# Kernel tuning notes

Hardware: AMD Instinct MI355X
Metric: run time of the kernel (lower is better)

## Reference

```python
import math
import numpy as np
import jax, jax.numpy as jnp
from jax import lax

D_MODEL = 1024
BATCH = 16
SEQ = 256
DEPTH = 2
DEC_BATCH = 2
DEC_SEQ = 1024
PAST_LEN = 512

GRID_W = 64
Q_BLOCK = 128
EPS = 1e-6
ROPE_BASE = 10000.0

MLA_HEADS = 8
MLA_Q_RANK = 256
MLA_KV_RANK = 128
MLA_NOPE = 64
MLA_ROPE = 32
MLA_V = 64
MLA_QK = MLA_NOPE + MLA_ROPE
RET_HEADS = 4
RET_DK = 64
RET_DV = 128
RET_CHUNK = 64
DIFF_HEADS = 4
DIFF_DH = 64
DIFF_W = DIFF_HEADS * 2 * DIFF_DH
RWKV_HEADS = 8
RWKV_HS = 64
RWKV_W = RWKV_HEADS * RWKV_HS
RWKV_W_LORA = 64
RWKV_A_LORA = 64
RWKV_G_LORA = 128
D_FF = 2816

EVEN_SIZES = (MLA_Q_RANK, MLA_KV_RANK, MLA_ROPE, RET_HEADS * RET_DK, RET_HEADS * RET_DK, RET_HEADS * RET_DV, RET_HEADS * RET_DV)
EVEN_IN = sum(EVEN_SIZES)
RWKV_SIZES = (RWKV_W, RWKV_W, RWKV_W, RWKV_W_LORA, RWKV_W_LORA, RWKV_A_LORA, RWKV_A_LORA, RWKV_G_LORA)
RWKV_IN = sum(RWKV_SIZES)
ODD_SIZES = (DIFF_W, DIFF_W, DIFF_W, RWKV_IN)
ODD_IN = sum(ODD_SIZES)


def rms_norm(x, g):
    xf = x.astype(jnp.float32)
    y = xf * lax.rsqrt(jnp.mean(jnp.square(xf), axis=-1, keepdims=True) + EPS)
    return (y * g.astype(jnp.float32)).astype(x.dtype)


def split_cols(x, sizes):
    idx = np.cumsum(sizes)[:-1].tolist()
    return jnp.split(x, idx, axis=-1)


def modulation(cond, ada_w, ada_b):
    m = (jax.nn.silu(cond) @ ada_w + ada_b)[:, None, :]
    return jnp.split(m, 6, axis=-1)


def axial_rope(row, col, rot_dim):
    n_freq = rot_dim // 4
    inv = ROPE_BASE ** (-jnp.arange(n_freq, dtype=jnp.float32) / n_freq)
    ang = jnp.concatenate([row.astype(jnp.float32)[:, None] * inv, col.astype(jnp.float32)[:, None] * inv], -1)
    return jnp.cos(ang), jnp.sin(ang)


def apply_rope(x, cos, sin):
    shape = (x.shape[1],) + (1,) * (x.ndim - 3) + (cos.shape[-1],)
    cos, sin = cos.reshape(shape), sin.reshape(shape)
    xf = x.astype(jnp.float32)
    x1, x2 = xf[..., 0::2], xf[..., 1::2]
    out = jnp.stack([x1 * cos - x2 * sin, x1 * sin + x2 * cos], -1).reshape(x.shape)
    return out.astype(x.dtype)


def rope_tail(x, cos, sin):
    r = 2 * cos.shape[-1]
    return jnp.concatenate([x[..., :-r], apply_rope(x[..., -r:], cos, sin)], -1)


def centred_neighbours(x):
    xp = jnp.pad(x, ((0, 0), (1, 1), (0, 0)))
    return 0.5 * (xp[:, :-2] + xp[:, 2:])


def dwconv3(x, w, b):
    xp = jnp.pad(x, ((0, 0), (1, 1), (0, 0)))
    return xp[:, :-2] * w[0] + x * w[1] + xp[:, 2:] * w[2] + b


def attend_blocks(q, k, v):
    b, nq, h, dq = q.shape
    nb = nq // Q_BLOCK
    scale = dq ** -0.5
    qb = jnp.moveaxis(q.reshape(b, nb, Q_BLOCK, h, dq), 1, 0)

    def one_block(qi):
        s = jnp.einsum('bqhd,bkhd->bhqk', qi, k).astype(jnp.float32) * scale
        p = jax.nn.softmax(s, axis=-1).astype(v.dtype)
        return jnp.einsum('bhqk,bkhe->bqhe', p, v)

    o = lax.map(one_block, qb)
    return jnp.moveaxis(o, 0, 1).reshape(b, nq, h, v.shape[-1])


def diff_attend_blocks(q, k, v, lam):
    b, nq, h, _, d = q.shape
    nb = nq // Q_BLOCK
    scale = d ** -0.5
    qb = jnp.moveaxis(q.reshape(b, nb, Q_BLOCK, h, 2, d), 1, 0)

    def one_block(qi):
        s = jnp.einsum('bqhcd,bkhcd->bchqk', qi, k).astype(jnp.float32) * scale
        p = jax.nn.softmax(s, axis=-1)
        w = (p[:, 0] - lam * p[:, 1]).astype(v.dtype)
        return jnp.einsum('bhqk,bkhe->bqhe', w, v)

    o = lax.map(one_block, qb)
    return jnp.moveaxis(o, 0, 1).reshape(b, nq, h, v.shape[-1])


def retention_chunks(q, k, v, log_g, s0):
    b, n, h, _ = q.shape
    dv = v.shape[-1]
    nc = n // RET_CHUNK

    def chunks(t):
        return jnp.moveaxis(t.astype(jnp.float32).reshape(b, nc, RET_CHUNK, h, t.shape[-1]), 1, 0)

    pos = jnp.arange(RET_CHUNK, dtype=jnp.float32)
    diff = pos[:, None] - pos[None, :]
    intra = jnp.where(diff >= 0, jnp.exp(log_g[:, None, None] * jnp.maximum(diff, 0.0)), 0.0)
    q_dec = jnp.exp(log_g[None, :] * (pos[:, None] + 1.0))
    k_dec = jnp.exp(log_g[None, :] * (RET_CHUNK - 1.0 - pos[:, None]))
    c_dec = jnp.exp(log_g * RET_CHUNK)

    def step(state, inp):
        qc, kc, vc = inp
        scores = jnp.einsum('bihd,bjhd->bhij', qc, kc) * intra
        o = jnp.einsum('bhij,bjhe->bihe', scores, vc) + jnp.einsum('bihd,bhde->bihe', qc * q_dec[:, :, None], state)
        state = state * c_dec[:, None, None] + jnp.einsum('bjhd,bjhe->bhde', kc * k_dec[:, :, None], vc)
        return state, o

    state, o = lax.scan(step, s0.astype(jnp.float32), (chunks(q), chunks(k), chunks(v)))
    return jnp.moveaxis(o, 0, 1).reshape(b, n, h, dv), state


def retention_bidir(q, k, v, decay_logit, s0f, s0b):
    log_g = -jax.nn.softplus(-decay_logit.astype(jnp.float32))
    o_f, s_f = retention_chunks(q, k, v, log_g[0], s0f)
    o_b, s_b = retention_chunks(q[:, ::-1], k[:, ::-1], v[:, ::-1], log_g[1], s0b)
    return o_f + o_b[:, ::-1], s_f, s_b


def rwkv7_scan(r, decay, k, v, kk, a, s0):
    def step(state, inp):
        r_t, w_t, k_t, v_t, kk_t, a_t = inp
        sa = jnp.einsum('bhvk,bhk->bhv', state, kk_t)
        state = (state * w_t[:, :, None, :] - sa[..., None] * (kk_t * a_t)[:, :, None, :]
                 + v_t[..., None] * k_t[:, :, None, :])
        return state, jnp.einsum('bhvk,bhk->bhv', state, r_t)

    xs = tuple(jnp.moveaxis(t, 1, 0) for t in (r, decay, k, v, kk, a))
    state, y = lax.scan(step, s0.astype(jnp.float32), xs)
    return jnp.moveaxis(y, 0, 1), state


def rwkv_inputs(p, mu, w0, w_up, a0, a_up, g_up, k_k, k_a):
    b, n, _ = p.shape
    p = p + (centred_neighbours(p) - p) * mu
    r, k, v, wdf, wdb, adf, adb, gd = split_cols(p, RWKV_SIZES)
    hs = (b, n, RWKV_HEADS, RWKV_HS)
    r, k, v = (t.astype(jnp.float32).reshape(hs) for t in (r, k, v))
    kk = k * k_k.reshape(RWKV_HEADS, RWKV_HS)
    kk = kk * lax.rsqrt(jnp.sum(kk * kk, axis=-1, keepdims=True) + EPS)
    g = jax.nn.sigmoid(gd) @ g_up
    dirs = []
    for d, (wd, ad) in enumerate(((wdf, adf), (wdb, adb))):
        pre = (w0[d] + jnp.tanh(wd) @ w_up[d]).astype(jnp.float32)
        decay = jnp.exp(-jnp.exp(-jax.nn.softplus(-pre) - 0.5)).reshape(hs)
        a = jax.nn.sigmoid((a0[d] + ad @ a_up[d]).astype(jnp.float32)).reshape(hs)
        k_d = k * (1.0 + (a - 1.0) * k_a.reshape(RWKV_HEADS, RWKV_HS))
        dirs.append((decay, a, k_d))
    return r, v, kk, g, dirs


def rwkv_mix(rw, s0f, s0b, r_k, gn):
    r, v, kk, g, dirs = rw
    (w_f, a_f, k_f), (w_b, a_b, k_b) = dirs
    b, n = r.shape[:2]
    y_f, s_f = rwkv7_scan(r, w_f, k_f, v, kk, a_f, s0f)
    y_b, s_b = rwkv7_scan(r[:, ::-1], w_b[:, ::-1], k_b[:, ::-1], v[:, ::-1], kk[:, ::-1], a_b[:, ::-1], s0b)
    y = rms_norm(y_f + y_b[:, ::-1], gn.reshape(RWKV_HEADS, RWKV_HS))
    bonus = (jnp.sum(r * k_f * r_k, -1, keepdims=True) + jnp.sum(r * k_b * r_k, -1, keepdims=True)) * v
    return (y + bonus).reshape(b, n, RWKV_W) * g, s_f, s_b


def mla_keys_values(ckv, krope, w_ukv, kn):
    b, n, _ = ckv.shape
    kv = (ckv @ w_ukv).reshape(b, n, MLA_HEADS, MLA_NOPE + MLA_V)
    k_nope, v = kv[..., :MLA_NOPE], kv[..., MLA_NOPE:]
    k_rope = jnp.broadcast_to(krope[:, :, None, :], (b, n, MLA_HEADS, MLA_ROPE))
    return rms_norm(jnp.concatenate([k_nope, k_rope], -1), kn), v


def even_inputs(h, pe):
    w_in, q_norm, kv_norm, w_uq, w_ukv, qn, kn = pe[:7]
    b, n, _ = h.shape
    cq, ckv, krope, rq, rk, rv, rg = split_cols(h @ w_in, EVEN_SIZES)
    q = rms_norm((rms_norm(cq, q_norm) @ w_uq).reshape(b, n, MLA_HEADS, MLA_QK), qn)
    ckv = rms_norm(ckv, kv_norm)
    k, v = mla_keys_values(ckv, krope, w_ukv, kn)
    rq = rq.reshape(b, n, RET_HEADS, RET_DK)
    rk = rk.reshape(b, n, RET_HEADS, RET_DK) * (RET_DK ** -0.5)
    rv = rv.reshape(b, n, RET_HEADS, RET_DV)
    return q, k, v, ckv, krope, rq, rk, rv, rg


def even_output(mla_o, ret_o, rg, ret_gn, dtype):
    b, n = mla_o.shape[:2]
    ret = jax.nn.silu(rg) * rms_norm(ret_o, ret_gn.reshape(RET_HEADS, RET_DV)).reshape(b, n, -1)
    return jnp.concatenate([mla_o.reshape(b, n, -1).astype(dtype), ret.astype(dtype)], -1)


def even_context(h, pe):
    q, k, v, ckv, krope, rq, rk, rv, rg = even_inputs(h, pe)
    mla_o = attend_blocks(q, k, v)
    s0 = jnp.zeros((h.shape[0], RET_HEADS, RET_DK, RET_DV), jnp.float32)
    ret_o, s_f, s_b = retention_bidir(rq, rk, rv, pe[7], s0, s0)
    out = even_output(mla_o, ret_o, rg, pe[8], h.dtype)
    return out, ckv, krope, jnp.stack([s_f, s_b], 1).astype(h.dtype)


def even_latent(h, ckv_c, krope_c, st, pe, cos, sin):
    q, k, v, _, _, rq, rk, rv, rg = even_inputs(h, pe)
    q, k = rope_tail(q, cos, sin), rope_tail(k, cos, sin)
    k_c, v_c = mla_keys_values(ckv_c, krope_c, pe[4], pe[6])
    mla_o = attend_blocks(q, jnp.concatenate([k, k_c], 1), jnp.concatenate([v, v_c], 1))
    ret_o, _, _ = retention_bidir(rq, rk, rv, pe[7], st[:, 0], st[:, 1])
    return even_output(mla_o, ret_o, rg, pe[8], h.dtype)


def odd_inputs(h, po):
    w_in, qn, kn = po[:3]
    b, n, _ = h.shape
    dq, dk, dv, p = split_cols(h @ w_in, ODD_SIZES)
    q = rms_norm(dq.reshape(b, n, DIFF_HEADS, 2, DIFF_DH), qn)
    k = rms_norm(dk.reshape(b, n, DIFF_HEADS, 2, DIFF_DH), kn)
    v = dv.reshape(b, n, DIFF_HEADS, 2 * DIFF_DH)
    rw = rwkv_inputs(p, *po[5:13])
# ... rest of the reference not shown
```

## Files before the change

### kernel.hip

```cpp
#include <hip/hip_runtime.h>
#include <cstdio>
#include <cstdint>

#define LAS __attribute__((address_space(3)))
typedef unsigned short bf16_t;
typedef short bf16x8 __attribute__((ext_vector_type(8)));
typedef short bf16x4 __attribute__((ext_vector_type(4)));
typedef float f32x4 __attribute__((ext_vector_type(4)));
typedef float f32x2 __attribute__((ext_vector_type(2)));
typedef unsigned u32x2 __attribute__((ext_vector_type(2)));
typedef unsigned u32x4 __attribute__((ext_vector_type(4)));

#define REP_MASK 0u
#define ATT_REP 0
#define SCAN_REP 0
#ifndef CHUNKED_SCAN
#define CHUNKED_SCAN 1
#endif
#ifndef ONE_LAUNCH
#define ONE_LAUNCH 1
#endif

constexpr int NTHREADS = 512;
constexpr int LDS_BYTES = 144 * 1024;
// ... 1319 lines not shown
            const f32x4 v0 = SHIFT4(1024 + lane * 8), v1 = SHIFT4(1024 + lane * 8 + 4);
            *(f32x4*)(VV + o) = v0; *(f32x4*)(VV + o + 4) = v1;
            const f32x4 kk0 = k0 * *(const f32x4*)(p.in(39) + lane * 8), kk1 = k1 * *(const f32x4*)(p.in(39) + lane * 8 + 4);
            float ss = (kk0[0] * kk0[0] + kk0[1] * kk0[1]) + (kk0[2] * kk0[2] + kk0[3] * kk0[3]) + (kk1[0] * kk1[0] + kk1[1] * kk1[1]) + (kk1[2] * kk1[2] + kk1[3] * kk1[3]);
            ss = oct_sum(ss);
            const float rn = rsqrtf(ss + EPS);
            *(f32x4*)(KK + o) = kk0 * rn; *(f32x4*)(KK + o + 4) = kk1 * rn;
        }
        {
            const f32x4 a = SHIFT4(1536 + lane * 4);
            u32x2 w;
            if (lane < 32) { w.x = pack2(tanhf_(a[0]), tanhf_(a[1])); w.y = pack2(tanhf_(a[2]), tanhf_(a[3])); *(u32x2*)(TW + (size_t)row * 128 + lane * 4) = w; }
            else { w.x = pack2(a[0], a[1]); w.y = pack2(a[2], a[3]); *(u32x2*)(AD + (size_t)row * 128 + (lane - 32) * 4) = w; }
            if (lane < 32) { const f32x4 g = SHIFT4(1792 + lane * 4); w.x = pack2(sigmoidf_(g[0]), sigmoidf_(g[1])); w.y = pack2(sigmoidf_(g[2]), sigmoidf_(g[3])); *(u32x2*)(SG + (size_t)row * 128 + lane * 4) = w; }
        }
#define SHIFTED(col) 0
#undef SHIFTED
    }
}

constexpr int SC_T = 16;
constexpr int SC_BUF = 2 * SC_T * 6 * 64;
__device__ __forceinline__ void phase_l1_mix(const Frame& F, const PRef& p) {
    unsigned char* ws = p.ws();
    const bf16_t* Q = (const bf16_t*)(ws + WS_QD); const bf16_t* K = (const bf16_t*)(ws + WS_KD); const bf16_t* VT = (const bf16_t*)(ws + WS_VDT);
    AttnOutBf16 ao{(bf16_t*)(ws + WS_DO), 1024};
    float gq = 0.f, gk = 0.f;
    for (int i = 0; i < 64; ++i) { gq = fmaxf(gq, fabsf(p.in(29)[i])); gk = fmaxf(gk, fabsf(p.in(30)[i])); }
    const float shift = 8.0f * gq * gk;
    for (int slot = 0; slot * F.G < 512; ++slot) { const int u = F.G == 256 ? attn_unit_xcd(F.bid, slot) : F.bid + slot * F.G; if (u < 512) attn_block<64, 128, 4>(F, Q, K, VT, ao, u, shift); }
}

__device__ __forceinline__ float dpp_xor1(float x) { return __int_as_float(__builtin_amdgcn_update_dpp(0, __float_as_int(x), 0xB1, 0xF, 0xF, true)); }
__device__ __forceinline__ float dpp_xor2(float x) { return __int_as_float(__builtin_amdgcn_update_dpp(0, __float_as_int(x), 0x4E, 0xF, 0xF, true)); }
#define VFMA(d, a, b, c) asm("v_fma_f32 %0, %1, %2, %3" : "=v"(d) : "v"(a), "v"(b), "v"(c))
#define VFMAN(d, a, b, c) asm("v_fma_f32 %0, -%1, %2, %3" : "=v"(d) : "v"(a), "v"(b), "v"(c))
#define VMUL(d, a, b) asm("v_mul_f32 %0, %1, %2" : "=v"(d) : "v"(a), "v"(b))
#define VADD(d, a, b) asm("v_add_f32 %0, %1, %2" : "=v"(d) : "v"(a), "v"(b))
#define QUAD_SUM_ASM(x) asm("s_nop 1\n\tv_add_f32_dpp %0, %0, %0 quad_perm:[1,0,3,2] row_mask:0xf bank_mask:0xf bound_ctrl:1\n\ts_nop 1\n\t" \
    "v_add_f32_dpp %0, %0, %0 quad_perm:[2,3,0,1] row_mask:0xf bank_mask:0xf bound_ctrl:1" : "+v"(x))
#define ROW16_SUM_ASM(x) asm("s_nop 1\n\tv_add_f32_dpp %0, %0, %0 quad_perm:[1,0,3,2] row_mask:0xf bank_mask:0xf bound_ctrl:1\n\ts_nop 1\n\t" \
    "v_add_f32_dpp %0, %0, %0 quad_perm:[2,3,0,1] row_mask:0xf bank_mask:0xf bound_ctrl:1\n\ts_nop 1\n\t" \
    "v_add_f32_dpp %0, %0, %0 row_half_mirror row_mask:0xf bank_mask:0xf bound_ctrl:1\n\ts_nop 1\n\t" \
    "v_add_f32_dpp %0, %0, %0 row_mirror row_mask:0xf bank_mask:0xf bound_ctrl:1" : "+v"(x))
constexpr int SREC = 400;
template <int KPL> struct ScanVecs { f32x4 w[KPL / 4], kka[KPL / 4], kd[KPL / 4], kk[KPL / 4], r[KPL / 4]; float v, c1, c2; };
template <int KPL>
__device__ __forceinline__ void scan_load(ScanVecs<KPL>& x, const LAS float* v6, int koff, int row) {
#pragma unroll
    for (int q = 0; q < KPL / 4; ++q) {
        x.w[q] = *(const LAS f32x4*)(v6 + 0 * 64 + koff + q * 4); x.kka[q] = *(const LAS f32x4*)(v6 + 1 * 64 + koff + q * 4); x.kd[q] = *(const LAS f32x4*)(v6 + 2 * 64 + koff + q * 4);
        x.kk[q] = *(const LAS f32x4*)(v6 + 3 * 64 + koff + q * 4); x.r[q] = *(const LAS f32x4*)(v6 + 4 * 64 + koff + q * 4);
    }
    x.v = v6[5 * 64 + row]; x.c1 = v6[384]; x.c2 = v6[385];
}
template <int MODE>
__device__ __forceinline__ void scan_unit(const Frame& F, const PRef& p, int unit) {
    constexpr int T = 32, NSTEPS = MODE == 0 ? 1024 : 256, BUF = T * SREC, NCHUNK = NSTEPS / T;
    constexpr int KPL = MODE == 0 ? 4 : 16, NQ = KPL / 4;
    unsigned char* ws = p.ws();
    const float* RR = (const float*)(ws + WS_RR); const float* KR = (const float*)(ws + WS_KR); const float* VV = (const float*)(ws + WS_VV); const float* KK = (const float*)(ws + WS_KK);
    const float* DEC = (const float*)(ws + WS_DEC); const float* AA = (const float*)(ws + WS_AA);
    float* YY = (float*)(ws + WS_YY);
    const float* k_a = p.in(40);
    LAS float* sb = (LAS float*)F.lds;
    const int lane = F.lane;
    const bool loader = F.wave >= 4;
    const bool compute = F.wave < 4;
    const int cid = MODE == 0 ? (unit >> 2) : unit;
    const int cb = cid >> 4, chh = (cid >> 1) & 7, cd = cid & 1;
    const int cbase = MODE == 0 ? NCTX + cb * 1024 : cb * 256;
    if (loader) {
        const int lt = F.tid - 256;
        f32x4 pa[2][6], pb[2][6];
        const f32x4 ka4 = *(const f32x4*)(k_a + chh * 64 + (lt & 15) * 4), rk4 = *(const f32x4*)(p.in(41) + chh * 64 + (lt & 15) * 4);
        float* BON = (float*)(ws + WS_BON) + (size_t)cd * NTOK * 8 + chh;
        const bool wbon = MODE == 1 || (unit & 3) == 0;
#define SC_LOAD(pre, chunk) do { _Pragma("unroll") for (int it = 0; it < 2; ++it) { const int item = it * 256 + lt; const int stp = item >> 4, k = (item & 15) * 4; \
            const int j_ = (chunk) * T + stp; const int tok = cbase + (cd ? NSTEPS - 1 - j_ : j_); const size_t o_ = (size_t)tok * 512 + chh * 64 + k; \
            pre[it][0] = *(const f32x4*)(DEC + (size_t)cd * NTOK * 512 + o_); pre[it][1] = *(const f32x4*)(AA + (size_t)cd * NTOK * 512 + o_); pre[it][2] = *(const f32x4*)(KR + o_); \
            pre[it][3] = *(const f32x4*)(KK + o_); pre[it][4] = *(const f32x4*)(RR + o_); pre[it][5] = *(const f32x4*)(VV + o_); } } while (0)
#define SC_WRITE(pre, buf, chunk) do { _Pragma("unroll") for (int it = 0; it < 2; ++it) { const int item = it * 256 + lt; const int stp = item >> 4, k = (item & 15) * 4; \
            const f32x4 a_ = pre[it][1], kk_ = pre[it][3], r_ = pre[it][4], w_ = pre[it][0]; LAS float* d_ = sb + (buf) * BUF + stp * SREC + k; \
            const f32x4 bb_ = kk_ * a_, kd_ = pre[it][2] * (1.0f + (a_ - 1.0f) * ka4); \
            *(LAS f32x4*)(d_) = w_; *(LAS f32x4*)(d_ + 64) = bb_; *(LAS f32x4*)(d_ + 128) = kd_; *(LAS f32x4*)(d_ + 192) = kk_; \
            *(LAS f32x4*)(d_ + 256) = w_ * r_; *(LAS f32x4*)(d_ + 320) = pre[it][5]; \
            const f32x4 p1_ = bb_ * r_, p2_ = kd_ * r_; const float c1_ = row16_sum((p1_[0] + p1_[1]) + (p1_[2] + p1_[3])), c2_ = row16_sum((p2_[0] + p2_[1]) + (p2_[2] + p2_[3])); \
            const f32x4 p3_ = p2_ * rk4; const float c3_ = row16_sum((p3_[0] + p3_[1]) + (p3_[2] + p3_[3])); \
            if ((lt & 15) == 0) { LAS float* e_ = sb + (buf) * BUF + stp * SREC + 384; e_[0] = c1_; e_[1] = c2_; \
                if (wbon) { const int j2_ = (chunk) * T + stp; BON[(size_t)(cbase + (cd ? NSTEPS - 1 - j2_ : j2_)) * 8] = c3_; } } } } while (0)
        SC_LOAD(pa, 0); SC_LOAD(pb, 1); SC_WRITE(pa, 0, 0); SC_LOAD(pa, 2);
        __syncthreads();
        for (int cnk = 0; cnk < NCHUNK; cnk += 2) {
            if (cnk + 1 < NCHUNK) { SC_WRITE(pb, (cnk + 1) & 1, cnk + 1); if (cnk + 3 < NCHUNK) SC_LOAD(pb, cnk + 3); }
            __syncthreads();
            if (cnk + 2 < NCHUNK) { SC_WRITE(pa, (cnk + 2) & 1, cnk + 2); if (cnk + 4 < NCHUNK) SC_LOAD(pa, cnk + 4); }
            __syncthreads();
        }
#undef SC_LOAD
#undef SC_WRITE
    } else if (compute) {
        const int row = MODE == 0 ? (unit & 3) * 16 + F.wave * 4 + (lane >> 4) : F.wave * 16 + (lane >> 2);
        const int kq = MODE == 0 ? (lane & 15) : (lane & 3), koff = kq * KPL;
        f32x4 S[NQ];
        if (MODE == 0) {
            const float* s0 = p.in(7) + (size_t)(((cb * 2 + cd) * 8 + chh) * 64 + row) * 64 + koff;
#pragma unroll
            for (int q = 0; q < NQ; ++q) S[q] = *(const f32x4*)(s0 + q * 4);
        } else {
#pragma unroll
            for (int q = 0; q < NQ; ++q) S[q] = (f32x4){0.f, 0.f, 0.f, 0.f};
        }
        __syncthreads();
        float* yp = YY + (size_t)cd * NTOK * 512 + chh * 64 + row;
        for (int cnk = 0; cnk < NCHUNK; ++cnk) {
            const LAS float* bufp = sb + (cnk & 1) * BUF;
            ScanVecs<KPL> cur, nxt;
            scan_load<KPL>(cur, bufp, koff, row);
#pragma unroll 2
            for (int stp = 0; stp < T; ++stp) {
                scan_load<KPL>(nxt, bufp + (stp + 1 < T ? stp + 1 : stp) * SREC, koff, row);
                const int j_ = cnk * T + stp; const int tok = cbase + (cd ? NSTEPS - 1 - j_ : j_);
                f32x4 a4 = S[0] * cur.kk[0], y4 = S[0] * cur.r[0];
#pragma unroll
                for (int q = 1; q < NQ; ++q) { a4 = a4 + S[q] * cur.kk[q]; y4 = y4 + S[q] * cur.r[q]; }
                float sa = (a4[0] + a4[1]) + (a4[2] + a4[3]), ys = (y4[0] + y4[1]) + (y4[2] + y4[3]);
                if (MODE == 0) {
                    sa += DPPF(sa, 0xB1); ys += DPPF(ys, 0xB1); sa += DPPF(sa, 0x4E); ys += DPPF(ys, 0x4E);
                    sa += DPPF(sa, 0x141); ys += DPPF(ys, 0x141); sa += DPPF(sa, 0x140); ys += DPPF(ys, 0x140);
                } else { sa += DPPF(sa, 0xB1); ys += DPPF(ys, 0xB1); sa += DPPF(sa, 0x4E); ys += DPPF(ys, 0x4E); }
                const float vr = cur.v;
#pragma unroll
                for (int q = 0; q < NQ; ++q) S[q] = S[q] * cur.w[q] + (vr * cur.kd[q] - sa * cur.kka[q]);
                if (kq == 0) yp[(size_t)tok * 512] = ys - sa * cur.c1 + vr * cur.c2;
                cur = nxt;
            }
            __syncthreads();
        }
        if (MODE == 1) {
            float* so = p.out() + OUT_SRWKV + (size_t)(((cb * 2 + cd) * 8 + chh) * 64 + row) * 64 + koff;
#pragma unroll
            for (int q = 0; q < NQ; ++q) *(f32x4*)(so + q * 4) = S[q];
        }
    } else {
        __syncthreads();
        for (int cnk = 0; cnk < NCHUNK; ++cnk) __syncthreads();
    }
}
constexpr int CI_AP = 0, CI_RH = 2304, CI_BT = 4608, CI_KT = 7168, CI_MP = 9728, CI_PP = 10368, CI_GL = 11520, CI_VT = 11776, CI_SZ = 14336;
constexpr int CS_AH = 0, CS_BH = 2304, CS_KH = 4608, CS_SZ = 6912;
constexpr int CS_NM = CS_BH, CS_TM = CS_BH + 1024, CS_MM = CS_BH + 2048;
constexpr int CIMG0 = 0, CSCR0 = 8 * CI_SZ;
static_assert(CSCR0 + 4 * CS_SZ <= LDS_BYTES - LDS_WORK, "chunked scan LDS");
constexpr size_t WS_GIMG = WS_HB;
static_assert((size_t)32 * 12 * 4 * CI_SZ <= (size_t)2 * NTOK * 1024 * 2, "hand-off images do not fit HB + OB");
constexpr int SCAN_FLAG_WORD = 3584;
template <int MODE, int ROLE>
__device__ __forceinline__ void scanc_unit(const Frame& F, const PRef& p, int cid, int hid = 0) {
    constexpr int NSTEPS = MODE == 0 ? 1024 : 256, NCH = NSTEPS / 16, NG = NCH / 4;
    unsigned char* ws = p.ws();
    const float* RR = (const float*)(ws + WS_RR); const float* KR = (const float*)(ws + WS_KR); const float* VV = (const float*)(ws + WS_VV); const float* KK = (const float*)(ws + WS_KK);
    const float* DEC = (const float*)(ws + WS_DEC); const float* AA = (const float*)(ws + WS_AA);
    float* YY = (float*)(ws + WS_YY);
    LAS unsigned char* L = F.lds;
    const int lane = F.lane, fr = lane & 15, g = lane >> 4, w = F.wave;
    const int cb = cid >> 4, chh = (cid >> 1) & 7, cd = cid & 1;
    const int cbase = MODE == 0 ? NCTX + cb * 1024 : cb * 256;
#define TOK_OF(step) (cbase + (cd ? NSTEPS - 1 - (step) : (step)))
    unsigned* hflag = (unsigned*)(ws + WS_BAR) + SCAN_FLAG_WORD + cid * 16;
    unsigned char* gimg = ws + WS_GIMG + (size_t)cid * 12 * 4 * CI_SZ;
    const __amdgpu_buffer_rsrc_t grs = wt_rsrc(gimg, (size_t)12 * 4 * CI_SZ);
    if (w >= 4 || ROLE == 2) {
        if (ROLE == 2 && w < 4) {
            for (int grp = hid; grp < NG; grp += 4) {
                const int og = grp - (grp >> 2) - 1;
                __syncthreads();
                for (int i = F.tid; i < 4 * CI_SZ / 16; i += NTHREADS) wt_store16(grs, (size_t)og * 4 * CI_SZ + (size_t)i * 16, *(const LAS u32x4*)(L + CIMG0 + (size_t)i * 16));
                asm volatile("s_waitcnt vmcnt(0)" ::: "memory");
                __syncthreads();
                if (F.tid == 0) __hip_atomic_store(hflag + grp, 1u, __ATOMIC_RELAXED, __HIP_MEMORY_SCOPE_AGENT);
                __syncthreads();
            }
            return;
        }
        const int j = w - 4, k = lane;
        LAS unsigned char* SC = L + CSCR0 + j * CS_SZ;
        const float ka = p.in(40)[chh * 64 + k];
        const size_t colo = (size_t)chh * 64 + k;
        const float* decp = DEC + (size_t)cd * NTOK * 512; const float* aap = AA + (size_t)cd * NTOK * 512;
        float rw[16], rkk[16], ra[16], rkr[16], rr[16], rv[16];
#define PREP_LOAD(chunk) do { _Pragma("unroll") for (int t = 0; t < 16; ++t) { const size_t o_ = (size_t)TOK_OF((chunk) * 16 + t) * 512 + colo; \
            rw[t] = decp[o_]; rkk[t] = KK[o_]; ra[t] = aap[o_]; rkr[t] = KR[o_]; rr[t] = RR[o_]; rv[t] = VV[o_]; } } while (0)
        PREP_LOAD(ROLE == 2 ? hid * 4 + j : j);
        for (int grp = (ROLE == 2 ? hid : 0); grp < NG; grp += (ROLE == 2 ? 4 : 1)) {
            LAS unsigned char* IM = L + CIMG0 + ((ROLE == 2 ? 0 : (grp & 1) * 4) + j) * CI_SZ;
            if (ROLE == 1 && (grp & 3)) {
                if (lane == 0) { unsigned sp = 0; while (__hip_atomic_load(hflag + grp, __ATOMIC_RELAXED, __HIP_MEMORY_SCOPE_AGENT) == 0u && ++sp < (1u << 22)) __builtin_amdgcn_s_sleep(2); }
                asm volatile("" ::: "memory");
                for (int i = lane; i < CI_SZ / 16; i += 64)
                    *(LAS u32x4*)(IM + (size_t)i * 16) = __builtin_bit_cast(u32x4, __builtin_amdgcn_raw_buffer_load_b128(grs, (int)(((size_t)(grp - (grp >> 2) - 1) * 4 + j) * CI_SZ + (size_t)i * 16), 0, 16));
                __syncthreads();
                continue;
            }
            float ah[16]; float G = 1.0f;
#pragma unroll
            for (int t2 = 0; t2 < 8; ++t2) {
                float bh2[2], kh2[2];
#pragma unroll
                for (int u = 0; u < 2; ++u) {
                    const int t = 2 * t2 + u;
                    const float bb = rkk[t] * ra[t], kd = rkr[t] * (1.0f + (ra[t] - 1.0f) * ka);
                    ah[t] = -rkk[t] * G;
                    G *= rw[t];
                    const float inv = __builtin_amdgcn_rcpf(G);
                    const float bh = bb * inv, kh = kd * inv, rh = rr[t] * G;
                    bh2[u] = bh; kh2[u] = kh;
                    *(LAS bf16_t*)(SC + CS_AH + t * 144 + k * 2) = f2bf(ah[t]);
                    *(LAS bf16_t*)(SC + CS_BH + t * 144 + k * 2) = f2bf(bh);
                    *(LAS bf16_t*)(SC + CS_KH + t * 144 + k * 2) = f2bf(kh);
                    *(LAS bf16_t*)(IM + CI_RH + t * 144 + k * 2) = f2bf(rh);
                }
                *(LAS unsigned*)(IM + CI_BT + k * 40 + t2 * 4) = pack2(bh2[0], bh2[1]);
                *(LAS unsigned*)(IM + CI_KT + k * 40 + t2 * 4) = pack2(kh2[0], kh2[1]);
                *(LAS unsigned*)(IM + CI_VT + k * 40 + t2 * 4) = pack2(rv[2 * t2], rv[2 * t2 + 1]);
            }
            *(LAS float*)(IM + CI_GL + k * 4) = G;
            { const int ng_ = grp + (ROLE == 0 ? 1 : 4); if (ng_ < NG) PREP_LOAD(ng_ * 4 + j); }
            f32x4 dN = (f32x4){0.f, 0.f, 0.f, 0.f}, dM = dN, dPb = dN, dPk = dN;
#pragma unroll
            for (int s = 0; s < 2; ++s) {
                const int fo = fr * 144 + (4 * s + g) * 16;
                const bf16x8 fa = *(const LAS bf16x8*)(SC + CS_AH + fo), fb = *(const LAS bf16x8*)(SC + CS_BH + fo), fk = *(const LAS bf16x8*)(SC + CS_KH + fo), frh = *(const LAS bf16x8*)(IM + CI_RH + fo);
                dN = __builtin_amdgcn_mfma_f32_16x16x32_bf16(fa, fb, dN, 0, 0, 0); dM = __builtin_amdgcn_mfma_f32_16x16x32_bf16(fa, fk, dM, 0, 0, 0);
                dPb = __builtin_amdgcn_mfma_f32_16x16x32_bf16(frh, fb, dPb, 0, 0, 0); dPk = __builtin_amdgcn_mfma_f32_16x16x32_bf16(frh, fk, dPk, 0, 0, 0);
            }
#pragma unroll
            for (int r = 0; r < 4; ++r) {
                const int t = 4 * g + r;
                *(LAS float*)(SC + CS_MM + (t * 16 + fr) * 4) = fr < t ? dM[r] : 0.f;
                *(LAS bf16_t*)(IM + CI_PP + t * 72 + fr * 2) = f2bf(fr <= t ? dPb[r] : 0.f);
                *(LAS bf16_t*)(IM + CI_PP + t * 72 + (16 + fr) * 2) = f2bf(fr <= t ? dPk[r] : 0.f);
            }
            float Tc[16];
            Tc[0] = fr == 0 ? 1.0f : 0.f;
#pragma unroll
            for (int i = 1; i < 16; ++i) {
                float s0_ = fr == i ? 1.0f : 0.f, s1_ = 0.f;
#pragma unroll
                for (int jj = 0; jj < i; ++jj) {
                    const float nij = RDLANE(dN[i & 3], jj + 16 * (i >> 2));
                    if (jj & 1) s1_ += nij * Tc[jj]; else s0_ += nij * Tc[jj];
                }
                Tc[i] = s0_ + s1_;
            }
            if (g == 0) {
#pragma unroll
                for (int i = 0; i < 16; ++i) *(LAS float*)(SC + CS_TM + (i * 16 + fr) * 4) = Tc[i];
            }
#pragma unroll
            for (int i = 0; i < 16; ++i) {
                float s0_ = 0.f, s1_ = 0.f;
#pragma unroll
                for (int jj = 0; jj <= i; ++jj) { const float tij = RDLANE(Tc[i], jj); if (jj & 1) s1_ += tij * ah[jj]; else s0_ += tij * ah[jj]; }
                *(LAS bf16_t*)(IM + CI_AP + i * 144 + k * 2) = f2bf(s0_ + s1_);
            }
            {
                const int i = lane >> 2, j4 = (lane & 3) * 4;
                f32x4 macc = (f32x4){0.f, 0.f, 0.f, 0.f};
#pragma unroll
                for (int t = 0; t < 16; ++t) macc += *(const LAS f32x4*)(SC + CS_MM + (t * 16 + j4) * 4) * *(const LAS float*)(SC + CS_TM + (i * 16 + t) * 4);
                u32x2 pk; pk.x = pack2(macc[0], macc[1]); pk.y = pack2(macc[2], macc[3]);
                *(LAS u32x2*)(IM + CI_MP + i * 40 + j4 * 2) = pk;
            }
            if (ROLE == 2) {
                const int og = grp - (grp >> 2) - 1;
                __syncthreads();
                for (int i = F.tid; i < 4 * CI_SZ / 16; i += NTHREADS) wt_store16(grs, (size_t)og * 4 * CI_SZ + (size_t)i * 16, *(const LAS u32x4*)(L + CIMG0 + (size_t)i * 16));
                asm volatile("s_waitcnt vmcnt(0)" ::: "memory");
                __syncthreads();
                __syncthreads();
                continue;
            }
            __syncthreads();
        }
        if (ROLE == 2) return;
        __syncthreads();
#undef PREP_LOAD
    } else {
        f32x4 S[4];
        if (MODE == 0) {
            const float* s0 = p.in(7) + (size_t)(((cb * 2 + cd) * 8 + chh) * 64 + 16 * w + fr) * 64;
#pragma unroll
            for (int kt = 0; kt < 4; ++kt) S[kt] = *(const f32x4*)(s0 + 16 * kt + 4 * g);
        } else {
#pragma unroll
            for (int kt = 0; kt < 4; ++kt) S[kt] = (f32x4){0.f, 0.f, 0.f, 0.f};
        }
        float* yp = YY + (size_t)cd * NTOK * 512 + chh * 64 + 16 * w + fr;
        __syncthreads();
        for (int grp = 0; grp < NG; ++grp) {
#pragma unroll
            for (int c4 = 0; c4 < 4; ++c4) {
                const LAS unsigned char* IM = L + CIMG0 + ((grp & 1) * 4 + c4) * CI_SZ;
                u32x2 oa[2][2], orh[2][2], obt[4], okt[4]; f32x4 ogl[4];
#pragma unroll
                for (int s = 0; s < 2; ++s) {
                    oa[s][0] = *(const LAS u32x2*)(IM + CI_AP + fr * 144 + (32 * s + 4 * g) * 2); oa[s][1] = *(const LAS u32x2*)(IM + CI_AP + fr * 144 + (32 * s + 16 + 4 * g) * 2);
                    orh[s][0] = *(const LAS u32x2*)(IM + CI_RH + fr * 144 + (32 * s + 4 * g) * 2); orh[s][1] = *(const LAS u32x2*)(IM + CI_RH + fr * 144 + (32 * s + 16 + 4 * g) * 2);
                }
                const u32x2 vq = *(const LAS u32x2*)(IM + CI_VT + (16 * w + fr) * 40 + g * 8);
                const u32x2 m0 = *(const LAS u32x2*)(IM + CI_MP + fr * 40 + g * 8);
                const u32x2 p0 = *(const LAS u32x2*)(IM + CI_PP + fr * 72 + g * 8), p1 = *(const LAS u32x2*)(IM + CI_PP + fr * 72 + 32 + g * 8);
#pragma unroll
                for (int kt = 0; kt < 4; ++kt) {
                    obt[kt] = *(const LAS u32x2*)(IM + CI_BT + (16 * kt + fr) * 40 + g * 8); okt[kt] = *(const LAS u32x2*)(IM + CI_KT + (16 * kt + fr) * 40 + g * 8);
                    ogl[kt] = *(const LAS f32x4*)(IM + CI_GL + (16 * kt + 4 * g) * 4);
                }
                bf16x8 Sp[2];
#pragma unroll
                for (int s = 0; s < 2; ++s) { u32x4 pk; pk.x = pack2(S[2 * s][0], S[2 * s][1]); pk.y = pack2(S[2 * s][2], S[2 * s][3]); pk.z = pack2(S[2 * s + 1][0], S[2 * s + 1][1]); pk.w = pack2(S[2 * s + 1][2], S[2 * s + 1][3]); Sp[s] = __builtin_bit_cast(bf16x8, pk); }
                f32x4 U = (f32x4){0.f, 0.f, 0.f, 0.f}, Y = U;
#pragma unroll
                for (int s = 0; s < 2; ++s) {
                    U = __builtin_amdgcn_mfma_f32_16x16x32_bf16(__builtin_bit_cast(bf16x8, (u32x4){oa[s][0].x, oa[s][0].y, oa[s][1].x, oa[s][1].y}), Sp[s], U, 0, 0, 0);
                    Y = __builtin_amdgcn_mfma_f32_16x16x32_bf16(__builtin_bit_cast(bf16x8, (u32x4){orh[s][0].x, orh[s][0].y, orh[s][1].x, orh[s][1].y}), Sp[s], Y, 0, 0, 0);
                }
                U = __builtin_amdgcn_mfma_f32_16x16x32_bf16(__builtin_bit_cast(bf16x8, (u32x4){m0.x, m0.y, 0u, 0u}), __builtin_bit_cast(bf16x8, (u32x4){vq.x, vq.y, vq.x, vq.y}), U, 0, 0, 0);
                u32x4 uvk; uvk.x = pack2(U[0], U[1]); uvk.y = pack2(U[2], U[3]); uvk.z = vq.x; uvk.w = vq.y;
                const bf16x8 UV = __builtin_bit_cast(bf16x8, uvk);
#pragma unroll
                for (int kt = 0; kt < 4; ++kt) {
                    const f32x4 acc = __builtin_amdgcn_mfma_f32_16x16x32_bf16(__builtin_bit_cast(bf16x8, (u32x4){obt[kt].x, obt[kt].y, okt[kt].x, okt[kt].y}), UV, S[kt], 0, 0, 0);
                    S[kt] = acc * ogl[kt];
                }
                Y = __builtin_amdgcn_mfma_f32_16x16x32_bf16(__builtin_bit_cast(bf16x8, (u32x4){p0.x, p0.y, p1.x, p1.y}), UV, Y, 0, 0, 0);
                const int step0 = (grp * 4 + c4) * 16 + 4 * g;
#pragma unroll
                for (int r = 0; r < 4; ++r) yp[(size_t)TOK_OF(step0 + r) * 512] = Y[r];
            }
            __syncthreads();
        }
        if (MODE == 1) {
            float* so = p.out() + OUT_SRWKV + (size_t)(((cb * 2 + cd) * 8 + chh) * 64 + 16 * w + fr) * 64;
#pragma unroll
            for (int kt = 0; kt < 4; ++kt) *(f32x4*)(so + 16 * kt + 4 * g) = S[kt];
        }
    }
#undef TOK_OF
}
__device__ __forceinline__ void phase_l1_scanc(const Frame& F, const PRef& p) {
    if (F.G > 128) {
        if (F.bid < 32) scanc_unit<0, 1>(F, p, F.bid);
        else if (F.bid < 128) scanc_unit<0, 2>(F, p, (F.bid - 32) & 31, 1 + ((F.bid - 32) >> 5));
        else for (int u = F.bid - 128; u < 256; u += F.G - 128) scanc_unit<1, 0>(F, p, u);
    } else { FOR_UNITS(u, 288, 0) { if (u < 32) scanc_unit<0, 0>(F, p, u); else scanc_unit<1, 0>(F, p, u - 32); } }
}
__device__ __forceinline__ void phase_l1_scan(const Frame& F, const PRef& p) {
    const int half = F.G / 2;
    if (F.bid < half) {
        for (int u = F.bid; u < 128; u += half) { const int xcd = u & 7, idx = u >> 3; scan_unit<0>(F, p, (((idx >> 2) * 8 + xcd) << 2) | (idx & 3)); }
    } else {
        for (int u = F.bid - half; u < 256; u += F.G - half) scan_unit<1>(F, p, u);
    }
}

__device__ __forceinline__ void phase_l1_comb(const Frame& F, const PRef& p) {
    unsigned char* ws = p.ws();
    const float* RR = (const float*)(ws + WS_RR); const float* KR = (const float*)(ws + WS_KR); const float* VV = (const float*)(ws + WS_VV);
    const float* AA = (const float*)(ws + WS_AA); const float* GG = (const float*)(ws + WS_GG); const float* YY = (const float*)(ws + WS_YY);
    bf16_t* OB = (bf16_t*)(ws + WS_OB);
    const int nw = F.G * 8, lane = F.lane;
    const bf16_t* DO = (const bf16_t*)(ws + WS_DO);
    const float lam_init = 0.8f - 0.6f * 0.74081822068171788f;
    const float lam = __expf(wave_sum(p.in(31)[lane] * p.in(31)[64 + lane])) - __expf(wave_sum(p.in(31)[128 + lane] * p.in(31)[192 + lane])) + lam_init;
    for (int row = F.bid * 8 + F.wave; row < NTOK; row += nw) {
#pragma unroll
        for (int h = 0; h < 4; ++h) {
            const unsigned a = *(const unsigned*)(DO + (size_t)row * 1024 + (2 * h) * 128 + 2 * lane), b = *(const unsigned*)(DO + (size_t)row * 1024 + (2 * h + 1) * 128 + 2 * lane);
            const float d0 = bf2f(a & 0xffffu) - lam * bf2f(b & 0xffffu), d1 = bf2f(a >> 16) - lam * bf2f(b >> 16);
            const float rstd = rsqrtf(wave_sum(d0 * d0 + d1 * d1) * (1.0f / 128.0f) + EPS) * (1.0f - lam_init);
            const f32x2 gn = *(const f32x2*)(p.in(32) + h * 128 + 2 * lane);
            *(unsigned*)(OB + (size_t)row * 1024 + h * 128 + 2 * lane) = pack2(d0 * rstd * gn[0], d1 * rstd * gn[1]);
        }
        const size_t o = (size_t)row * 512 + lane * 8;
        const f32x4 yf0 = *(const f32x4*)(YY + o), yf1 = *(const f32x4*)(YY + o + 4), yb0 = *(const f32x4*)(YY + (size_t)NTOK * 512 + o), yb1 = *(const f32x4*)(YY + (size_t)NTOK * 512 + o + 4);
        const f32x4 v0 = *(const f32x4*)(VV + o), v1 = *(const f32x4*)(VV + o + 4), g0 = *(const f32x4*)(GG + o), g1 = *(const f32x4*)(GG + o + 4);
        const f32x4 n0 = *(const f32x4*)(p.in(42) + lane * 8), n1 = *(const f32x4*)(p.in(42) + lane * 8 + 4);
        const float* BON = (const float*)(ws + WS_BON);
#if CHUNKED_SCAN
        float bs = 0.f;
        {
            const f32x4 r0 = *(const f32x4*)(RR + o), r1 = *(const f32x4*)(RR + o + 4), k0 = *(const f32x4*)(KR + o), k1 = *(const f32x4*)(KR + o + 4);
            const f32x4 af0 = *(const f32x4*)(AA + o), af1 = *(const f32x4*)(AA + o + 4), ab0 = *(const f32x4*)(AA + (size_t)NTOK * 512 + o), ab1 = *(const f32x4*)(AA + (size_t)NTOK * 512 + o + 4);
            const f32x4 ka0 = *(const f32x4*)(p.in(40) + lane * 8), ka1 = *(const f32x4*)(p.in(40) + lane * 8 + 4), rk0 = *(const f32x4*)(p.in(41) + lane * 8), rk1 = *(const f32x4*)(p.in(41) + lane * 8 + 4);
            const f32x4 t0 = r0 * rk0 * k0 * (2.0f + (af0 + ab0 - 2.0f) * ka0), t1 = r1 * rk1 * k1 * (2.0f + (af1 + ab1 - 2.0f) * ka1);
            bs = oct_sum((t0[0] + t0[1]) + (t0[2] + t0[3]) + (t1[0] + t1[1]) + (t1[2] + t1[3]));
        }
#else
        const float bs = BON[(size_t)row * 8 + (lane >> 3)] + BON[(size_t)NTOK * 8 + (size_t)row * 8 + (lane >> 3)];
#endif
        const f32x4 y0 = yf0 + yb0, y1 = yf1 + yb1;
        float ss = (y0[0] * y0[0] + y0[1] * y0[1]) + (y0[2] * y0[2] + y0[3] * y0[3]) + (y1[0] * y1[0] + y1[1] * y1[1]) + (y1[2] * y1[2] + y1[3] * y1[3]);
        ss = oct_sum(ss);
        const float rstd = rsqrtf(ss * (1.0f / 64.0f) + EPS);
        const f32x4 o0 = (y0 * rstd * n0 + bs * v0) * g0, o1 = (y1 * rstd * n1 + bs * v1) * g1;
        u32x4 w; w.x = pack2(o0[0], o0[1]); w.y = pack2(o0[2], o0[3]); w.z = pack2(o1[0], o1[1]); w.w = pack2(o1[2], o1[3]);
        *(u32x4*)(OB + (size_t)row * 1024 + 512 + lane * 8) = w;
    }
}

constexpr int NPHASE = 26;
#ifndef PH_ONLY
#define PH_ONLY -1
#endif
#if ONE_LAUNCH
#define SEAM() xcd_barrier(bar)
#else
#define SEAM() do {} while (0)
#endif
#define IN(k) (lo <= (k) && (k) < hi && (PH_ONLY < 0 || (k) == PH_ONLY))
#define END(k) do { if (IN((k) + 1)) SEAM(); } while (0)
#ifndef REP_MASK
#define REP_MASK 0u
#endif
#define REPS(k) for (int rep_ = 0; rep_ < 1 + (int)(((unsigned)REP_MASK >> (k)) & 1u); ++rep_, __syncthreads())

constexpr size_t WS_PARTA = WS_BIG;
constexpr size_t WS_PARTD = WS_U;
static_assert(WS_PARTD + (size_t)2 * NTOK * 1024 * 4 <= WS_ACT, "down-projection slabs overlap ACT");
template <int l>
__device__ __forceinline__ void layer_phases(const Frame& F, const PRef& p, const int lo, const int hi, const XcdBarrier bar) {
    constexpr int pb = 1 + l * 12;
    if (IN(pb + 0)) { REPS(pb + 0) {
        unsigned char* ws = p.ws(); const float* ml = (const float*)(ws + WS_MOD) + (size_t)l * 3 * 6144;
        if (l == 0) phase_norm(F, p.in(0), p.in(1), nullptr, nullptr, nullptr, p.in(12), ml + 1024, ml + 0, (bf16_t*)(ws + WS_HB), true);
        else { float* xbuf = p.out(); phase_norm(F, xbuf, xbuf + (size_t)NCTX * 1024, (const bf16_t*)(ws + WS_PARTD), (const float*)(ws + WS_MOD) + 5120, xbuf, p.in(12) + 1024, ml + 1024, ml + 0, (bf16_t*)(ws + WS_HB), true); }
        } END(pb + 0); }
    if (IN(pb + 1)) { REPS(pb + 1) {
        unsigned char* ws = p.ws();
        if (l == 0) { BigDesc g{(const bf16_t*)(ws + WS_HB), (const bf16_t*)(ws + WS_WAIN), 1024, 1024, 24, 8, 1, 1024}; EpiF32WT E{wt_rsrc(ws + WS_P0, (size_t)NTOK * 2048 * 4), 2048}; gemm_big<false>(F, g, E); if (F.G == 256) cvt_group(F, p, 1, 192, 64, 0); else cvt_group(F, p, 1, 0, F.G, 0); }
        else {
            BigDesc g{(const bf16_t*)(ws + WS_HB), (const bf16_t*)(ws + WS_WBIN), 1024, 1024, 24, 14, 1, 1024}; EpiF32WT E{wt_rsrc(ws + WS_P1, (size_t)NTOK * 3584 * 4), 3584}; gemm_big<false, EpiF32WT, true>(F, g, E);
        }
        } END(pb + 1);
    }
    if (IN(pb + 2)) { REPS(pb + 2) { if (l == 0) phase_l0_tok(F, p); else phase_l1_tok(F, p); } END(pb + 2); }
    if (IN(pb + 3)) { REPS(pb + 3) {
        unsigned char* ws = p.ws();
        if (l == 0) {
            { GemmDesc g{(const bf16_t*)(ws + WS_CQN), (const bf16_t*)(ws + WS_WUQ), 256, 256, NTOK, 768, 256}; EpiF32 E{(float*)(ws + WS_QRAW), 768, 768}; gemm_s(F, g, E, 0); }
            { GemmDesc g{(const bf16_t*)(ws + WS_CKVN), (const bf16_t*)(ws + WS_WUKV), 128, 128, NKROW, 1024, 128}; EpiF32 E{(float*)(ws + WS_KVRAW), 1024, 1024}; gemm_s(F, g, E, 48 * 6); }
            phase_l0_prefix(F, p, 48 * 6 + 56 * 8);
        } else {
            const bf16_t* TW = (const bf16_t*)(ws + WS_TW); const bf16_t* AD = (const bf16_t*)(ws + WS_AD); const bf16_t* SG = (const bf16_t*)(ws + WS_SG);
            float* DEC = (float*)(ws + WS_DEC); float* AA = (float*)(ws + WS_AA);
            { GemmDesc g{TW, (const bf16_t*)(ws + WS_WWUP), 128, 64, NTOK, 512, 64}; EpiDecay E{DEC, p.in(34)}; gemm_s(F, g, E, 0); }
            { GemmDesc g{TW + 64, (const bf16_t*)(ws + WS_WWUP) + 512 * 64, 128, 64, NTOK, 512, 64}; EpiDecay E{DEC + (size_t)NTOK * 512, p.in(34) + 512}; gemm_s(F, g, E, 192); }
            { GemmDesc g{AD, (const bf16_t*)(ws + WS_WAUP), 128, 64, NTOK, 512, 64}; EpiSigm E{AA, p.in(36)}; gemm_s(F, g, E, 384); }
            { GemmDesc g{AD + 64, (const bf16_t*)(ws + WS_WAUP) + 512 * 64, 128, 64, NTOK, 512, 64}; EpiSigm E{AA + (size_t)NTOK * 512, p.in(36) + 512}; gemm_s(F, g, E, 576); }
            { GemmDesc g{SG, (const bf16_t*)(ws + WS_WGUP), 128, 128, NTOK, 512, 128}; EpiF32 E{(float*)(ws + WS_GG), 512, 512}; gemm_s(F, g, E, 768); }
            phase_l1_mix(F, p);
        }
        } END(pb + 3);
    }
    if (l == 0 && IN(pb + 4)) { REPS(pb + 4) { phase_l0_qkv(F, p); } END(pb + 4); }
    if (IN(pb + 5)) { REPS(pb + 5) { if (l == 0) phase_l0_mix(F, p); else {
#if CHUNKED_SCAN
            phase_l1_scanc(F, p);
#else
            phase_l1_scan(F, p);
#endif
        } } END(pb + 5); }
    if (l == 1 && IN(pb + 6)) { REPS(pb + 6) { phase_l1_comb(F, p); } END(pb + 6); }
    if (IN(pb + 7)) { REPS(pb + 7) {
        unsigned char* ws = p.ws();
        BigDesc g{(const bf16_t*)(ws + WS_OB), (const bf16_t*)(ws + WS_WOUT) + (size_t)l * 1024 * 1024, 1024, 1024, 24, 4, 2, 512};
        EpiPartWT E{wt_rsrc(ws + WS_PARTA, (size_t)2 * NTOK * 1024 * 2), (size_t)NTOK * 1024}; gemm_big<true>(F, g, E);
        if (l == 0) { if (F.G == 256) cvt_group(F, p, 3, 192, 64, 0); else cvt_group(F, p, 3, 0, F.G, 0); }
        } END(pb + 7);
    }
    if (IN(pb + 8)) { REPS(pb + 8) {
        unsigned char* ws = p.ws(); const float* ml = (const float*)(ws + WS_MOD) + (size_t)l * 3 * 6144; float* xbuf = p.out();
        const float* xa = l == 0 ? p.in(0) : xbuf; const float* xb = l == 0 ? p.in(1) : xbuf + (size_t)NCTX * 1024;
        phase_norm(F, xa, xb, (const bf16_t*)(ws + WS_PARTA), ml + 2048, xbuf, p.in(13) + l * 1024, ml + 4096, ml + 3072, (bf16_t*)(ws + WS_HB), true); } END(pb + 8); }
    if (IN(pb + 9)) { REPS(pb + 9) {
        unsigned char* ws = p.ws();
        const bf16_t* wup = (const bf16_t*)(ws + WS_WUP) + (size_t)l * 5632 * 1024;
        gemm_upgate(F, (const bf16_t*)(ws + WS_HB), wup, p.in(16) + (size_t)l * 3 * 5632, p.in(17) + (size_t)l * 5632, (bf16_t*)(ws + WS_ACT), (l == 1 && F.G == 256) ? 1 : 0);
        } END(pb + 9);
    }
    if (IN(pb + 11)) { REPS(pb + 11) {
        unsigned char* ws = p.ws();
        BigDesc g{(const bf16_t*)(ws + WS_ACT), (const bf16_t*)(ws + WS_WDN) + (size_t)l * 1024 * 2816, 2816, 2816, 24, 4, 2, 1408};
        if (l == 1 && F.G == 256) {
            unsigned* updone = (unsigned*)(ws + WS_BAR) + UPDONE_WORD;
            if (F.bid < 120) {
                const bf16_t* wup = (const bf16_t*)(ws + WS_WUP) + (size_t)l * 5632 * 1024;
                gemm_upgate(F, (const bf16_t*)(ws + WS_HB), wup, p.in(16) + (size_t)l * 3 * 5632, p.in(17) + (size_t)l * 5632, (bf16_t*)(ws + WS_ACT), 2);
                asm volatile("s_waitcnt vmcnt(0)" ::: "memory");
                __syncthreads();
                if (F.tid == 0) {
                    __builtin_amdgcn_fence(__ATOMIC_RELEASE, "agent");
                    (void)xb_add(updone, 1u);
                    if (F.bid >= 64 && F.bid < 112) { XB_SPIN(xb_ld(updone) < 120u, (unsigned*)(ws + WS_BAR)); __builtin_amdgcn_fence(__ATOMIC_ACQUIRE, "agent"); }
                }
                __syncthreads();
// ... 67 lines not shown
```

Measured before the change: 875.0 us.

## Offload all chunk-prep groups to helper blocks and prefetch hand-off images in consumer

The consumer (ROLE 1) block no longer computes every fourth chunk group itself. All groups are now produced by the three helper blocks (hid 0..2, stride 3), with overflow images stored in a second workspace region at WS_WUP. The consumer's prep waves become a pure fetch pipeline: they poll 16 flags with a ballot and register-prefetch the next group's image while the current one is committed to LDS. This frees the consumer's critical path from local prep work and overlaps the global loads, at the cost of reusing the WS_WUP workspace and reducing the unroll in the state-apply loop.

Measured after the change: 848.6 us. -3.0%, faster.

```diff
diff --git a/kernel.hip b/kernel.hip
--- a/kernel.hip
+++ b/kernel.hip
@@ -1495,6 +1495,7 @@
 constexpr int CS_NM = CS_BH, CS_TM = CS_BH + 1024, CS_MM = CS_BH + 2048;
 constexpr int CIMG0 = 0, CSCR0 = 8 * CI_SZ;
 static_assert(CSCR0 + 4 * CS_SZ <= LDS_BYTES - LDS_WORK, "chunked scan LDS");
+constexpr size_t WS_GIMG2 = WS_WUP;
 constexpr size_t WS_GIMG = WS_HB;
 static_assert((size_t)32 * 12 * 4 * CI_SZ <= (size_t)2 * NTOK * 1024 * 2, "hand-off images do not fit HB + OB");
 constexpr int SCAN_FLAG_WORD = 3584;
@@ -1512,13 +1513,13 @@
 #define TOK_OF(step) (cbase + (cd ? NSTEPS - 1 - (step) : (step)))
     unsigned* hflag = (unsigned*)(ws + WS_BAR) + SCAN_FLAG_WORD + cid * 16;
     unsigned char* gimg = ws + WS_GIMG + (size_t)cid * 12 * 4 * CI_SZ;
-    const __amdgpu_buffer_rsrc_t grs = wt_rsrc(gimg, (size_t)12 * 4 * CI_SZ);
+    unsigned char* gimg2 = ws + WS_GIMG2 + (size_t)cid * 4 * 4 * CI_SZ;
+    const __amdgpu_buffer_rsrc_t grs = wt_rsrc(gimg, (size_t)12 * 4 * CI_SZ), grs2 = wt_rsrc(gimg2, (size_t)4 * 4 * CI_SZ);
     if (w >= 4 || ROLE == 2) {
         if (ROLE == 2 && w < 4) {
-            for (int grp = hid; grp < NG; grp += 4) {
-                const int og = grp - (grp >> 2) - 1;
+            for (int grp = hid; grp < NG; grp += 3) {
                 __syncthreads();
-                for (int i = F.tid; i < 4 * CI_SZ / 16; i += NTHREADS) wt_store16(grs, (size_t)og * 4 * CI_SZ + (size_t)i * 16, *(const LAS u32x4*)(L + CIMG0 + (size_t)i * 16));
+                for (int i = F.tid; i < 4 * CI_SZ / 16; i += NTHREADS) wt_store16(grp < 12 ? grs : grs2, (size_t)(grp < 12 ? grp : grp - 12) * 4 * CI_SZ + (size_t)i * 16, *(const LAS u32x4*)(L + CIMG0 + (size_t)i * 16));
                 asm volatile("s_waitcnt vmcnt(0)" ::: "memory");
                 __syncthreads();
                 if (F.tid == 0) __hip_atomic_store(hflag + grp, 1u, __ATOMIC_RELAXED, __HIP_MEMORY_SCOPE_AGENT);
@@ -1527,6 +1528,27 @@
             return;
         }
         const int j = w - 4, k = lane;
+        if constexpr (ROLE == 1) {
+            u32x4 pf[CI_SZ / 16 / 64];
+            unsigned known = 0u;
+#define RUN_FETCH(grp_) do { const int g_ = (grp_); \
+                if (!((known >> g_) & 1u)) { unsigned sp = 0; for (;;) { const unsigned fl = lane < 16 ? __hip_atomic_load(hflag + lane, __ATOMIC_RELAXED, __HIP_MEMORY_SCOPE_AGENT) : 0u; \
+                    known = (unsigned)__builtin_amdgcn_ballot_w64(fl != 0u) & 0xffffu; if (((known >> g_) & 1u) || ++sp > (1u << 22)) break; __builtin_amdgcn_s_sleep(2); } } \
+                asm volatile("" ::: "memory"); \
+                _Pragma("unroll") for (int i = 0; i < CI_SZ / 16 / 64; ++i)        \
+                    pf[i] = __builtin_bit_cast(u32x4, __builtin_amdgcn_raw_buffer_load_b128(g_ < 12 ? grs : grs2, (int)(((size_t)(g_ < 12 ? g_ : g_ - 12) * 4 + j) * CI_SZ + (size_t)(i * 64 + lane) * 16), 0, 16)); } while (0)
+            RUN_FETCH(0);
+            for (int grp = 0; grp < NG; ++grp) {
+                LAS unsigned char* IM = L + CIMG0 + ((grp & 1) * 4 + j) * CI_SZ;
+#pragma unroll
+                for (int i = 0; i < CI_SZ / 16 / 64; ++i) *(LAS u32x4*)(IM + (size_t)(i * 64 + lane) * 16) = pf[i];
+                if (grp + 1 < NG) RUN_FETCH(grp + 1);
+                __syncthreads();
+            }
+            __syncthreads();
+#undef RUN_FETCH
+            return;
+        }
         LAS unsigned char* SC = L + CSCR0 + j * CS_SZ;
         const float ka = p.in(40)[chh * 64 + k];
         const size_t colo = (size_t)chh * 64 + k;
@@ -1535,16 +1557,8 @@
 #define PREP_LOAD(chunk) do { _Pragma("unroll") for (int t = 0; t < 16; ++t) { const size_t o_ = (size_t)TOK_OF((chunk) * 16 + t) * 512 + colo; \
             rw[t] = decp[o_]; rkk[t] = KK[o_]; ra[t] = aap[o_]; rkr[t] = KR[o_]; rr[t] = RR[o_]; rv[t] = VV[o_]; } } while (0)
         PREP_LOAD(ROLE == 2 ? hid * 4 + j : j);
-        for (int grp = (ROLE == 2 ? hid : 0); grp < NG; grp += (ROLE == 2 ? 4 : 1)) {
+        for (int grp = (ROLE == 2 ? hid : 0); grp < NG; grp += (ROLE == 2 ? 3 : 1)) {
             LAS unsigned char* IM = L + CIMG0 + ((ROLE == 2 ? 0 : (grp & 1) * 4) + j) * CI_SZ;
-            if (ROLE == 1 && (grp & 3)) {
-                if (lane == 0) { unsigned sp = 0; while (__hip_atomic_load(hflag + grp, __ATOMIC_RELAXED, __HIP_MEMORY_SCOPE_AGENT) == 0u && ++sp < (1u << 22)) __builtin_amdgcn_s_sleep(2); }
-                asm volatile("" ::: "memory");
-                for (int i = lane; i < CI_SZ / 16; i += 64)
-                    *(LAS u32x4*)(IM + (size_t)i * 16) = __builtin_bit_cast(u32x4, __builtin_amdgcn_raw_buffer_load_b128(grs, (int)(((size_t)(grp - (grp >> 2) - 1) * 4 + j) * CI_SZ + (size_t)i * 16), 0, 16));
-                __syncthreads();
-                continue;
-            }
             float ah[16]; float G = 1.0f;
 #pragma unroll
             for (int t2 = 0; t2 < 8; ++t2) {
@@ -1568,7 +1582,7 @@
                 *(LAS unsigned*)(IM + CI_VT + k * 40 + t2 * 4) = pack2(rv[2 * t2], rv[2 * t2 + 1]);
             }
             *(LAS float*)(IM + CI_GL + k * 4) = G;
-            { const int ng_ = grp + (ROLE == 0 ? 1 : 4); if (ng_ < NG) PREP_LOAD(ng_ * 4 + j); }
+            { const int ng_ = grp + (ROLE == 0 ? 1 : 3); if (ng_ < NG) PREP_LOAD(ng_ * 4 + j); }
             f32x4 dN = (f32x4){0.f, 0.f, 0.f, 0.f}, dM = dN, dPb = dN, dPk = dN;
 #pragma unroll
             for (int s = 0; s < 2; ++s) {
@@ -1616,9 +1630,8 @@
                 *(LAS u32x2*)(IM + CI_MP + i * 40 + j4 * 2) = pk;
             }
             if (ROLE == 2) {
-                const int og = grp - (grp >> 2) - 1;
                 __syncthreads();
-                for (int i = F.tid; i < 4 * CI_SZ / 16; i += NTHREADS) wt_store16(grs, (size_t)og * 4 * CI_SZ + (size_t)i * 16, *(const LAS u32x4*)(L + CIMG0 + (size_t)i * 16));
+                for (int i = F.tid; i < 4 * CI_SZ / 16; i += NTHREADS) wt_store16(grp < 12 ? grs : grs2, (size_t)(grp < 12 ? grp : grp - 12) * 4 * CI_SZ + (size_t)i * 16, *(const LAS u32x4*)(L + CIMG0 + (size_t)i * 16));
                 asm volatile("s_waitcnt vmcnt(0)" ::: "memory");
                 __syncthreads();
                 __syncthreads();
@@ -1642,7 +1655,7 @@
         float* yp = YY + (size_t)cd * NTOK * 512 + chh * 64 + 16 * w + fr;
         __syncthreads();
         for (int grp = 0; grp < NG; ++grp) {
-#pragma unroll
+#pragma unroll 2
             for (int c4 = 0; c4 < 4; ++c4) {
                 const LAS unsigned char* IM = L + CIMG0 + ((grp & 1) * 4 + c4) * CI_SZ;
                 u32x2 oa[2][2], orh[2][2], obt[4], okt[4]; f32x4 ogl[4];
@@ -1694,7 +1707,7 @@
 __device__ __forceinline__ void phase_l1_scanc(const Frame& F, const PRef& p) {
     if (F.G > 128) {
         if (F.bid < 32) scanc_unit<0, 1>(F, p, F.bid);
-        else if (F.bid < 128) scanc_unit<0, 2>(F, p, (F.bid - 32) & 31, 1 + ((F.bid - 32) >> 5));
+        else if (F.bid < 128) scanc_unit<0, 2>(F, p, (F.bid - 32) & 31, (F.bid - 32) >> 5);
         else for (int u = F.bid - 128; u < 256; u += F.G - 128) scanc_unit<1, 0>(F, p, u);
     } else { FOR_UNITS(u, 288, 0) { if (u < 32) scanc_unit<0, 0>(F, p, u); else scanc_unit<1, 0>(F, p, u - 32); } }
 }
```
